# Performance work log

Hardware: AMD Instinct MI355X
Metric: run time of the kernel (lower is better)

Reference implementation:

```python
"""One layer of a bidirectional hybrid encoder trunk, followed by a final RMSNorm.

Inputs:  x (BATCH, SEQ, D_MODEL) float32 residual stream,
         p (DEPTH, BATCH, SEQ, 256) float32 per-layer input embeddings,
         plus per-layer parameters stacked along a leading DEPTH axis.
Output:  (BATCH, SEQ, D_MODEL).

Per layer:
  h = RMSNorm(x); u = h @ W_in, whose columns are split into
    [RWKV-7 group | differential-attention group | two branch gates].
  Branch A: bidirectional RWKV-7 time mixing (centred token shift, data-dependent
    decay, in-context learning rate a, vector-valued delta-rule state, one scan per
    direction with its own decay / a parameters, directions summed, per-head GroupNorm,
    bonus term, low-rank output gate) -> projected to D_MODEL.
  Branch B: non-causal differential attention (softmax(Q1K1) - lambda softmax(Q2K2)) V
    with partial rotary (first quarter of each head dim), per-head RMSNorm,
    (1 - lambda_init) scaling, swept over 128-query blocks -> projected to D_MODEL.
  merged = sigmoid(gate_A) * A + sigmoid(gate_B) * B; x += merged @ W_out.
  x += relu(RMSNorm(x) @ W1)^2 @ W2.
  x += sigmoid(RMSNorm(x) @ W_pg) * (p[i] @ W_pp).
"""
import math
import jax, jax.numpy as jnp
from jax import lax

D_MODEL = 1024
BATCH = 2
SEQ = 8192
DEPTH = 1

RWKV_HEAD_DIM = 64
RWKV_HEADS = D_MODEL // (2 * RWKV_HEAD_DIM)
RWKV_WIDTH = RWKV_HEADS * RWKV_HEAD_DIM
DECAY_LORA = 64
ICLR_LORA = 64
GATE_LORA = 128
GN_EPS = 64e-5
N_DIR = 2

DA_HEAD_DIM = 64
DA_HEADS = D_MODEL // (4 * DA_HEAD_DIM)
DA_V_DIM = 2 * DA_HEAD_DIM
DA_QK_WIDTH = DA_HEADS * 2 * DA_HEAD_DIM
DA_V_WIDTH = DA_HEADS * DA_V_DIM
SUBLN_EPS = 1e-5
Q_BLOCK = 128

ROPE_THETA = 500000.0
ROPE_DIM = DA_HEAD_DIM // 4

D_FF = 4 * D_MODEL
PLE_DIM = 256
N_BRANCH = 2
RMS_EPS = 1e-6

RWKV_COLS = 3 * RWKV_WIDTH + N_DIR * DECAY_LORA + N_DIR * ICLR_LORA + GATE_LORA
DA_COLS = 2 * DA_QK_WIDTH + DA_V_WIDTH
GATE_COLS = N_BRANCH * D_MODEL
IN_COLS = RWKV_COLS + DA_COLS + GATE_COLS


def rmsnorm(x, g, eps=RMS_EPS):
    xf = x.astype(jnp.float32)
    y = xf * lax.rsqrt(jnp.mean(xf * xf, axis=-1, keepdims=True) + eps)
    return (y * g.astype(jnp.float32)).astype(x.dtype)


def centred_shift(u, mu_prev, mu_next):
    up = jnp.pad(u, ((0, 0), (1, 1), (0, 0)))
    return u + mu_prev * (up[:, :-2] - u) + mu_next * (up[:, 2:] - u)


def rwkv7_scan(r, w, k, v, kk, a, reverse):
    B, S, H, N = r.shape

    def step(state, inp):
        r_t, w_t, k_t, v_t, kk_t, a_t = inp
        sa = jnp.einsum('bhij,bhj->bhi', state, -kk_t)
        state = (state * w_t[:, :, None, :]
                 + sa[..., None] * (kk_t * a_t)[:, :, None, :]
                 + v_t[..., None] * k_t[:, :, None, :])
        y_t = jnp.einsum('bhij,bhj->bhi', state, r_t)
        return state, y_t

    xs = tuple(jnp.moveaxis(t, 1, 0) for t in (r, w, k, v, kk, a))
    s0 = jnp.zeros((B, H, N, N), jnp.float32)
    _, ys = lax.scan(step, s0, xs, reverse=reverse)
    return jnp.moveaxis(ys, 0, 1)


def rwkv7_branch(u, mu_prev, mu_next, w0, w2, a0, a2, g2, k_k, k_a, r_k, ln_w, ln_b, w_o):
    f32 = jnp.float32
    B, S, _ = u.shape
    H, N, W = RWKV_HEADS, RWKV_HEAD_DIM, RWKV_WIDTH
    u = centred_shift(u, mu_prev, mu_next).astype(f32)
    o1, o2, o3 = W, 2 * W, 3 * W
    o4 = o3 + N_DIR * DECAY_LORA
    o5 = o4 + N_DIR * ICLR_LORA
    r = u[..., :o1]
    k = u[..., o1:o2]
    v = u[..., o2:o3]
    wd = u[..., o3:o4].reshape(B, S, N_DIR, DECAY_LORA)
    ad = u[..., o4:o5].reshape(B, S, N_DIR, ICLR_LORA)
    gd = u[..., o5:]

    w_log = -jax.nn.softplus(-(w0.astype(f32) + jnp.einsum('bsdr,drc->bsdc', jnp.tanh(wd), w2.astype(f32)))) - 0.5
    decay = jnp.exp(-jnp.exp(w_log)).reshape(B, S, N_DIR, H, N)
    a = jax.nn.sigmoid(a0.astype(f32) + jnp.einsum('bsdr,drc->bsdc', ad, a2.astype(f32))).reshape(B, S, N_DIR, H, N)
    g = jax.nn.sigmoid(gd) @ g2.astype(f32)

    kk = (k * k_k.astype(f32)).reshape(B, S, H, N)
    kk = kk / jnp.maximum(jnp.sqrt(jnp.sum(kk * kk, axis=-1, keepdims=True)), 1e-12)
    r_h = r.reshape(B, S, H, N)
    v_h = v.reshape(B, S, H, N)
    k_dir = k.reshape(B, S, 1, H, N) * (1.0 + (a - 1.0) * k_a.astype(f32).reshape(H, N))

    y = (rwkv7_scan(r_h, decay[:, :, 0], k_dir[:, :, 0], v_h, kk, a[:, :, 0], False)
         + rwkv7_scan(r_h, decay[:, :, 1], k_dir[:, :, 1], v_h, kk, a[:, :, 1], True))

    mean = jnp.mean(y, axis=-1, keepdims=True)
    var = jnp.mean(jnp.square(y - mean), axis=-1, keepdims=True)
    y = ((y - mean) * lax.rsqrt(var + GN_EPS)).reshape(B, S, W)
    y = y * ln_w.astype(f32) + ln_b.astype(f32)
    bonus = jnp.sum(jnp.sum(r_h[:, :, None] * k_dir * r_k.astype(f32), axis=-1, keepdims=True), axis=2) * v_h
    y = (y + bonus.reshape(B, S, W)) * g
    return (y @ w_o.astype(f32)).astype(w_o.dtype)


def rope_tables(S):
    pos = jnp.arange(S, dtype=jnp.float32)
    inv_freq = ROPE_THETA ** (-jnp.arange(0, ROPE_DIM, 2, dtype=jnp.float32) / ROPE_DIM)
    ang = pos[:, None] * inv_freq[None, :]
    return jnp.cos(ang), jnp.sin(ang)


def partial_rope(x, cos, sin):
    half = ROPE_DIM // 2
    c = cos[:, None, None, :]
    s = sin[:, None, None, :]
    x1 = x[..., :half].astype(jnp.float32)
    x2 = x[..., half:ROPE_DIM].astype(jnp.float32)
    rot = jnp.concatenate([x1 * c - x2 * s, x2 * c + x1 * s], axis=-1)
    return jnp.concatenate([rot.astype(x.dtype), x[..., ROPE_DIM:]], axis=-1)


def diff_attn_branch(u, lq1, lk1, lq2, lk2, subln_w, w_o, lambda_init):
    f32 = jnp.float32
    B, S, _ = u.shape
    H, DH, DV = DA_HEADS, DA_HEAD_DIM, DA_V_DIM
    q = u[..., :DA_QK_WIDTH].reshape(B, S, H, 2, DH)
    k = u[..., DA_QK_WIDTH:2 * DA_QK_WIDTH].reshape(B, S, H, 2, DH)
    v = u[..., 2 * DA_QK_WIDTH:].reshape(B, S, H, DV)
    cos, sin = rope_tables(S)
    q = partial_rope(q, cos, sin) * (DH ** -0.5)
    k = partial_rope(k, cos, sin)
    lam = (jnp.exp(jnp.sum(lq1.astype(f32) * lk1.astype(f32)))
           - jnp.exp(jnp.sum(lq2.astype(f32) * lk2.astype(f32))) + lambda_init)

    kt = k.transpose(0, 2, 3, 1, 4)
    vt = v.transpose(0, 2, 1, 3)
    n_blk = S // Q_BLOCK
    qb = q.reshape(B, n_blk, Q_BLOCK, H, 2, DH).transpose(1, 0, 3, 4, 2, 5)

    def block(q_blk):
        s = jnp.einsum('bhcqd,bhckd->bhcqk', q_blk, kt).astype(f32)
        pr = jax.nn.softmax(s, axis=-1)
        pd = pr[:, :, 0] - lam * pr[:, :, 1]
        return jnp.einsum('bhqk,bhkv->bhqv', pd.astype(vt.dtype), vt)

    o = lax.map(block, qb)
    o = o.transpose(1, 0, 3, 2, 4).reshape(B, S, H, DV).astype(f32)
    o = o * lax.rsqrt(jnp.mean(o * o, axis=-1, keepdims=True) + SUBLN_EPS)
    o = o * subln_w.astype(f32) * (1.0 - lambda_init)
    return o.reshape(B, S, DA_V_WIDTH).astype(w_o.dtype) @ w_o


def setup_inputs(seed: int = 0) -> dict:
    key = jax.random.key(seed)
    ks = iter(jax.random.split(key, 40))
    L, D, W = DEPTH, D_MODEL, RWKV_WIDTH
    f32 = jnp.float32

    def nrm(shape, scale):
        return jax.random.normal(next(ks), shape, f32) * scale

    def gain(shape):
        return 1.0 + 0.05 * jax.random.normal(next(ks), shape, f32)

    def unif(shape, lo, hi):
        return jax.random.uniform(next(ks), shape, f32, lo, hi)

    return {
        "x": nrm((BATCH, SEQ, D), 1.0),
        "p": nrm((DEPTH, BATCH, SEQ, PLE_DIM), 1.0),
        "norm_mix": gain((L, D)),
        "w_in": nrm((L, D, IN_COLS), D ** -0.5),
        "shift_mu_prev": unif((L, RWKV_COLS), 0.0, 0.5),
        "shift_mu_next": unif((L, RWKV_COLS), 0.0, 0.5),
        "rwkv_w0": unif((L, N_DIR, W), -6.0, 1.0),
        "rwkv_w2": nrm((L, N_DIR, DECAY_LORA, W), 0.1 * DECAY_LORA ** -0.5),
        "rwkv_a0": nrm((L, N_DIR, W), 0.5),
        "rwkv_a2": nrm((L, N_DIR, ICLR_LORA, W), 0.1 * ICLR_LORA ** -0.5),
        "rwkv_g2": nrm((L, GATE_LORA, W), GATE_LORA ** -0.5),
        "rwkv_k_k": 0.85 + 0.05 * jax.random.normal(next(ks), (L, W), f32),
        "rwkv_k_a": gain((L, W)),
        "rwkv_r_k": nrm((L, RWKV_HEADS, RWKV_HEAD_DIM), 0.1),
        "rwkv_ln_w": gain((L, W)),
        "rwkv_ln_b": nrm((L, W), 0.01),
        "rwkv_w_o": nrm((L, W, D), W ** -0.5),
        "da_lq1": nrm((L, DA_HEAD_DIM), 0.1),
        "da_lk1": nrm((L, DA_HEAD_DIM), 0.1),
        "da_lq2": nrm((L, DA_HEAD_DIM), 0.1),
        "da_lk2": nrm((L, DA_HEAD_DIM), 0.1),
        "da_subln_w": gain((L, DA_V_DIM)),
        "da_w_o": nrm((L, DA_V_WIDTH, D), DA_V_WIDTH ** -0.5),
        "w_out": nrm((L, D, D), D ** -0.5),
        "norm_ffn": gain((L, D)),
        "w_ff1": nrm((L, D, D_FF), D ** -0.5),
        "w_ff2": nrm((L, D_FF, D), D_FF ** -0.5),
        "norm_ple": gain((L, D)),
        "w_ple_gate": nrm((L, D, D), D ** -0.5),
        "w_ple_proj": nrm((L, PLE_DIM, D), PLE_DIM ** -0.5),
        "norm_final": gain((D,)),
    }


def reference(x, p, norm_mix, w_in, shift_mu_prev, shift_mu_next, rwkv_w0, rwkv_w2, rwkv_a0,
              rwkv_a2, rwkv_g2, rwkv_k_k, rwkv_k_a, rwkv_r_k, rwkv_ln_w, rwkv_ln_b, rwkv_w_o,
              da_lq1, da_lk1, da_lq2, da_lk2, da_subln_w, da_w_o, w_out, norm_ffn, w_ff1, w_ff2,
              norm_ple, w_ple_gate, w_ple_proj, norm_final):
    B, S, D = x.shape
    for i in range(DEPTH):
        lambda_init = 0.8 - 0.6 * math.exp(-0.3 * i)
        h = rmsnorm(x, norm_mix[i])
        u = h @ w_in[i]
        u_rwkv = u[..., :RWKV_COLS]
        u_da = u[..., RWKV_COLS:RWKV_COLS + DA_COLS]
        gates = jax.nn.sigmoid(u[..., RWKV_COLS + DA_COLS:].astype(jnp.float32)).reshape(B, S, N_BRANCH, D)
        y_a = rwkv7_branch(u_rwkv, shift_mu_prev[i], shift_mu_next[i], rwkv_w0[i], rwkv_w2[i],
                           rwkv_a0[i], rwkv_a2[i], rwkv_g2[i], rwkv_k_k[i], rwkv_k_a[i], rwkv_r_k[i],
                           rwkv_ln_w[i], rwkv_ln_b[i], rwkv_w_o[i])
        y_b = diff_attn_branch(u_da, da_lq1[i], da_lk1[i], da_lq2[i], da_lk2[i], da_subln_w[i],
                               da_w_o[i], lambda_init)
        merged = (gates[:, :, 0] * y_a.astype(jnp.float32)
                  + gates[:, :, 1] * y_b.astype(jnp.float32)).astype(x.dtype)
        x = x + merged @ w_out[i]
        h = rmsnorm(x, norm_ffn[i])
        x = x + jnp.square(jax.nn.relu(h @ w_ff1[i])) @ w_ff2[i]
        h = rmsnorm(x, norm_ple[i])
        x = x + jax.nn.sigmoid(h @ w_ple_gate[i]) * (p[i] @ w_ple_proj[i])
    return rmsnorm(x, norm_final)
```

## Files before the change

kernel.hip:

```cpp
#include <hip/hip_runtime.h>
#include <hip/hip_cooperative_groups.h>
#include <cstdio>
namespace cg = cooperative_groups;

#define DI __device__ __forceinline__
typedef __attribute__((ext_vector_type(8))) short bf16x8;
typedef __attribute__((ext_vector_type(4))) short s16x4;
typedef __attribute__((ext_vector_type(16))) float f32x16;
typedef unsigned short bf16_t;
typedef unsigned u32x4 __attribute__((ext_vector_type(4)));

#define MFMA32(a, b, c) __builtin_amdgcn_mfma_f32_32x32x16_bf16((a), (b), (c), 0, 0, 0)

constexpr int T = 16384;
constexpr int SEQ = 8192;
constexpr int DM = 1024;
constexpr int NTHREADS = 256;

constexpr size_t OFF_WIN = 0;
constexpr size_t OFF_W1 = 11272192;
constexpr size_t OFF_W2F = 19660800;
constexpr size_t OFF_WOUT = 28049408;
constexpr size_t OFF_WPG = 30146560;
constexpr size_t OFF_WPP = 32243712;
// ... 14 lines not shown
constexpr size_t OFF_YB = 250216448;
constexpr size_t OFF_KTMP = OFF_YB;
constexpr size_t OFF_YA = OFF_Q;
constexpr size_t OFF_MERGED = OFF_K;
constexpr size_t OFF_XB = OFF_S;
constexpr size_t OFF_HFF = OFF_S + 33554432;
constexpr size_t OFF_H0 = OFF_S + 7 * SLOT;

struct Params {
  const float* in[31];
  float* out;
  unsigned char* ws;
};

DI bf16_t f2bf(float x) {
  unsigned u = __float_as_uint(x);
  u += 0x7fffu + ((u >> 16) & 1u);
  return (bf16_t)(u >> 16);
}
DI float bf2f(unsigned b) { return __uint_as_float(b << 16); }
typedef __bf16 bf16x2v __attribute__((ext_vector_type(2)));
typedef float f32x2v __attribute__((ext_vector_type(2)));
DI unsigned pack2(float a, float b) {
  f32x2v f = {a, b};
  bf16x2v r = __builtin_convertvector(f, bf16x2v);
  return __builtin_bit_cast(unsigned, r);
}
DI uint2 pack4(float a, float b, float c, float d) { return make_uint2(pack2(a, b), pack2(c, d)); }
DI float4 unpack4(uint2 v) {
  return make_float4(bf2f(v.x & 0xffffu), bf2f(v.x >> 16), bf2f(v.y & 0xffffu), bf2f(v.y >> 16));
}
DI float sigmoidf_(float x) { return 1.0f / (1.0f + __expf(-x)); }
DI unsigned xb_xcc_id();
DI int otid() { int t = threadIdx.x; asm volatile("" : "+v"(t)); return t; }
DI int crow(int i, int hh) { return (i & 3) + 8 * (i >> 2) + 4 * hh; }

template <int CTRL>
DI float dpp_add(float p) {
  int q = __builtin_amdgcn_update_dpp(0, __float_as_int(p), CTRL, 0xf, 0xf, false);
  return p + __int_as_float(q);
}
DI float row16_sum(float p) {
  p = dpp_add<0x128>(p);
  p = dpp_add<0x124>(p);
  p = dpp_add<0x122>(p);
  p = dpp_add<0x121>(p);
  return p;
}
DI float xor32_sum(float v) {
  auto r = __builtin_amdgcn_permlane32_swap(__float_as_uint(v), __float_as_uint(v), false, false);
  return __uint_as_float(r[0]) + __uint_as_float(r[1]);
}
DI float xor32_max(float v) {
  auto r = __builtin_amdgcn_permlane32_swap(__float_as_uint(v), __float_as_uint(v), false, false);
  return fmaxf(__uint_as_float(r[0]), __uint_as_float(r[1]));
}
DI float half32_sum(float v) {
  v = row16_sum(v);
  auto r = __builtin_amdgcn_permlane16_swap(__float_as_uint(v), __float_as_uint(v), false, false);
  return __uint_as_float(r[0]) + __uint_as_float(r[1]);
}
DI float wave_sum(float v) { return xor32_sum(half32_sum(v)); }

constexpr int LDT = 72;
constexpr int LDC = 132;
constexpr int SMEM_BYTES = 2 * 2 * 128 * LDT * 2;

template <bool AF32, int PROBE = 0, bool PF2 = true>
DI void gemm_tile(f32x16 (&acc)[2][2], const void* __restrict__ Aptr, int lda,
                  const bf16_t* __restrict__ Bt, int ldb, int K, int m0, unsigned char* smem) {
  const int tid = otid(), lane = tid & 63, wave = tid >> 6;
  const int wm = wave >> 1, wn = wave & 1;
  bf16_t* As = (bf16_t*)smem;
  bf16_t* Bs = As + 2 * 128 * LDT;
  const int nk = K >> 6;
  const bf16_t* A16 = (const bf16_t*)Aptr;
  const float* A32 = (const float*)Aptr;
  const unsigned aoff32 = AF32 ? (unsigned)((tid >> 4) * lda + (tid & 15) * 4) : (unsigned)((tid >> 3) * lda + (tid & 7) * 8);
  const unsigned boff32 = (unsigned)((tid >> 3) * ldb + (tid & 7) * 8);
  const float* A32b = A32 + (size_t)m0 * lda;
  const bf16_t* A16b = A16 + (size_t)m0 * lda;
#define GL32(p, kt_) { \
    const float* ab_ = A32b + (kt_) * 64; \
    p##f0 = *(const float4*)(ab_ + (aoff32 + (unsigned)(0 * 16 * lda))); \
    p##f1 = *(const float4*)(ab_ + (aoff32 + (unsigned)(1 * 16 * lda))); \
    p##f2 = *(const float4*)(ab_ + (aoff32 + (unsigned)(2 * 16 * lda))); \
    p##f3 = *(const float4*)(ab_ + (aoff32 + (unsigned)(3 * 16 * lda))); \
    p##f4 = *(const float4*)(ab_ + (aoff32 + (unsigned)(4 * 16 * lda))); \
    p##f5 = *(const float4*)(ab_ + (aoff32 + (unsigned)(5 * 16 * lda))); \
    p##f6 = *(const float4*)(ab_ + (aoff32 + (unsigned)(6 * 16 * lda))); \
    p##f7 = *(const float4*)(ab_ + (aoff32 + (unsigned)(7 * 16 * lda))); \
    const bf16_t* bb_ = Bt + (kt_) * 64; \
    p##b0 = *(const uint4*)(bb_ + (boff32 + (unsigned)(0 * 32 * ldb))); \
    p##b1 = *(const uint4*)(bb_ + (boff32 + (unsigned)(1 * 32 * ldb))); \
    p##b2 = *(const uint4*)(bb_ + (boff32 + (unsigned)(2 * 32 * ldb))); \
    p##b3 = *(const uint4*)(bb_ + (boff32 + (unsigned)(3 * 32 * ldb))); }
#define GL16(p, kt_) { \
    const bf16_t* ab_ = A16b + (kt_) * 64; \
    p##a0 = *(const uint4*)(ab_ + (aoff32 + (unsigned)(0 * 32 * lda))); \
    p##a1 = *(const uint4*)(ab_ + (aoff32 + (unsigned)(1 * 32 * lda))); \
    p##a2 = *(const uint4*)(ab_ + (aoff32 + (unsigned)(2 * 32 * lda))); \
    p##a3 = *(const uint4*)(ab_ + (aoff32 + (unsigned)(3 * 32 * lda))); \
    const bf16_t* bb_ = Bt + (kt_) * 64; \
    p##b0 = *(const uint4*)(bb_ + (boff32 + (unsigned)(0 * 32 * ldb))); \
    p##b1 = *(const uint4*)(bb_ + (boff32 + (unsigned)(1 * 32 * ldb))); \
    p##b2 = *(const uint4*)(bb_ + (boff32 + (unsigned)(2 * 32 * ldb))); \
    p##b3 = *(const uint4*)(bb_ + (boff32 + (unsigned)(3 * 32 * ldb))); }
#define SW32(p, buf_) { \
    bf16_t* d_ = As + (buf_) * 128 * LDT + (tid >> 4) * LDT + (tid & 15) * 4; \
    *(uint2*)(d_ + 0 * 16 * LDT) = pack4(p##f0.x, p##f0.y, p##f0.z, p##f0.w); \
    *(uint2*)(d_ + 1 * 16 * LDT) = pack4(p##f1.x, p##f1.y, p##f1.z, p##f1.w); \
    *(uint2*)(d_ + 2 * 16 * LDT) = pack4(p##f2.x, p##f2.y, p##f2.z, p##f2.w); \
    *(uint2*)(d_ + 3 * 16 * LDT) = pack4(p##f3.x, p##f3.y, p##f3.z, p##f3.w); \
    *(uint2*)(d_ + 4 * 16 * LDT) = pack4(p##f4.x, p##f4.y, p##f4.z, p##f4.w); \
    *(uint2*)(d_ + 5 * 16 * LDT) = pack4(p##f5.x, p##f5.y, p##f5.z, p##f5.w); \
    *(uint2*)(d_ + 6 * 16 * LDT) = pack4(p##f6.x, p##f6.y, p##f6.z, p##f6.w); \
    *(uint2*)(d_ + 7 * 16 * LDT) = pack4(p##f7.x, p##f7.y, p##f7.z, p##f7.w); \
    bf16_t* d2_ = Bs + (buf_) * 128 * LDT + (tid >> 3) * LDT + (tid & 7) * 8; \
    *(uint4*)(d2_ + 0 * 32 * LDT) = p##b0; *(uint4*)(d2_ + 1 * 32 * LDT) = p##b1; \
    *(uint4*)(d2_ + 2 * 32 * LDT) = p##b2; *(uint4*)(d2_ + 3 * 32 * LDT) = p##b3; }
#define SW16(p, buf_) { \
    bf16_t* d_ = As + (buf_) * 128 * LDT + (tid >> 3) * LDT + (tid & 7) * 8; \
    *(uint4*)(d_ + 0 * 32 * LDT) = p##a0; *(uint4*)(d_ + 1 * 32 * LDT) = p##a1; \
    *(uint4*)(d_ + 2 * 32 * LDT) = p##a2; *(uint4*)(d_ + 3 * 32 * LDT) = p##a3; \
    bf16_t* d2_ = Bs + (buf_) * 128 * LDT + (tid >> 3) * LDT + (tid & 7) * 8; \
    *(uint4*)(d2_ + 0 * 32 * LDT) = p##b0; *(uint4*)(d2_ + 1 * 32 * LDT) = p##b1; \
    *(uint4*)(d2_ + 2 * 32 * LDT) = p##b2; *(uint4*)(d2_ + 3 * 32 * LDT) = p##b3; }
  auto compute = [&](int buf) __attribute__((always_inline)) {
    const bf16_t* as = As + buf * 128 * LDT + (wm * 64 + (lane & 31)) * LDT + (lane >> 5) * 8;
    const bf16_t* bs = Bs + buf * 128 * LDT + (wn * 64 + (lane & 31)) * LDT + (lane >> 5) * 8;
#pragma unroll
    for (int ks = 0; ks < 4; ++ks) {
      bf16x8 a0 = *(const bf16x8*)(as + ks * 16);
      bf16x8 a1 = *(const bf16x8*)(as + 32 * LDT + ks * 16);
      bf16x8 b0 = *(const bf16x8*)(bs + ks * 16);
      bf16x8 b1 = *(const bf16x8*)(bs + 32 * LDT + ks * 16);
      acc[0][0] = MFMA32(a0, b0, acc[0][0]);
      acc[0][1] = MFMA32(a0, b1, acc[0][1]);
      acc[1][0] = MFMA32(a1, b0, acc[1][0]);
      acc[1][1] = MFMA32(a1, b1, acc[1][1]);
    }
  };
  __syncthreads();
  if (AF32) {
    float4 sf0, sf1, sf2, sf3, sf4, sf5, sf6, sf7;
    uint4 sb0, sb1, sb2, sb3;
    GL32(s, 0);
    SW32(s, 0);
    __syncthreads();
#pragma unroll 1
    for (int kt = 0; kt < nk - 1; ++kt) {
      const int buf = kt & 1;
      GL32(s, kt + 1);
      __builtin_amdgcn_sched_barrier(0);
      compute(buf);
      SW32(s, buf ^ 1);
      __syncthreads();
    }
    compute((nk - 1) & 1);
    __syncthreads();
  } else if (!PF2) {
    uint4 pa0, pa1, pa2, pa3, pb0, pb1, pb2, pb3;
    GL16(p, 0);
    SW16(p, 0);
    __syncthreads();
#pragma unroll 1
    for (int kt = 0; kt < nk - 1; ++kt) {
      const int buf = kt & 1;
      GL16(p, kt + 1);
      __builtin_amdgcn_sched_barrier(0);
      compute(buf);
      SW16(p, buf ^ 1);
      __syncthreads();
    }
    compute((nk - 1) & 1);
    __syncthreads();
  } else {
    uint4 pa0, pa1, pa2, pa3, pb0, pb1, pb2, pb3;
    uint4 qa0, qa1, qa2, qa3, qb0, qb1, qb2, qb3;
    GL16(p, 0);
    if (nk > 1) GL16(q, 1);
    SW16(p, 0);
    __syncthreads();
    int kt = 0;
#pragma unroll 1
    for (; kt + 2 < nk; kt += 2) {
      GL16(p, kt + 2);
      __builtin_amdgcn_sched_barrier(0);
      compute(0);
      SW16(q, 1);
      __syncthreads();
      if (kt + 3 < nk) GL16(q, kt + 3);
      __builtin_amdgcn_sched_barrier(0);
      compute(1);
      SW16(p, 0);
      __syncthreads();
    }
    if (kt + 1 < nk) {
      compute(0);
      SW16(q, 1);
      __syncthreads();
      compute(1);
      __syncthreads();
    } else {
      compute(0);
      __syncthreads();
    }
  }
#undef GL32
#undef GL16
#undef SW32
#undef SW16
}

DI void zero_acc(f32x16 (&acc)[2][2]) {
#pragma unroll
  for (int a = 0; a < 2; ++a)
#pragma unroll
    for (int b = 0; b < 2; ++b)
#pragma unroll
      for (int i = 0; i < 16; ++i) acc[a][b][i] = 0.f;
}

DI void stage_acc(const f32x16 (&acc)[2][2], unsigned char* smem) {
  const int tid = otid(), lane = tid & 63, wave = tid >> 6;
  const int wm = wave >> 1, wn = wave & 1, hh = lane >> 5;
  float* Cs = (float*)smem;
#pragma unroll
  for (int mi = 0; mi < 2; ++mi)
#pragma unroll
    for (int ni = 0; ni < 2; ++ni)
#pragma unroll
      for (int i = 0; i < 16; ++i)
        Cs[(wm * 64 + mi * 32 + crow(i, hh)) * LDC + wn * 64 + ni * 32 + (lane & 31)] = acc[mi][ni][i];
  __syncthreads();
}

DI void gemm_tile256(f32x16 (&acc)[4][2], const bf16_t* __restrict__ A16, int lda,
                     const bf16_t* __restrict__ Bt, int ldb, int K, int m0, unsigned char* smem) {
  const int tid = otid(), lane = tid & 63, wave = tid >> 6;
  const int wm = wave >> 1, wn = wave & 1;
  bf16_t* As = (bf16_t*)smem;
  bf16_t* Bs = As + 256 * LDT;
  const int nk = K >> 6;
  const unsigned aoff32 = (unsigned)((tid >> 3) * lda + (tid & 7) * 8);
  const unsigned boff32 = (unsigned)((tid >> 3) * ldb + (tid & 7) * 8);
  const bf16_t* A16b = A16 + (size_t)m0 * lda;
  uint4 a0, a1, a2, a3, a4, a5, a6, a7, b0, b1, b2, b3;
#define GL256(kt_) { \
    const bf16_t* ab_ = A16b + (kt_) * 64; \
    a0 = *(const uint4*)(ab_ + (aoff32 + (unsigned)(0 * 32 * lda))); \
    a1 = *(const uint4*)(ab_ + (aoff32 + (unsigned)(1 * 32 * lda))); \
    a2 = *(const uint4*)(ab_ + (aoff32 + (unsigned)(2 * 32 * lda))); \
    a3 = *(const uint4*)(ab_ + (aoff32 + (unsigned)(3 * 32 * lda))); \
    a4 = *(const uint4*)(ab_ + (aoff32 + (unsigned)(4 * 32 * lda))); \
    a5 = *(const uint4*)(ab_ + (aoff32 + (unsigned)(5 * 32 * lda))); \
    a6 = *(const uint4*)(ab_ + (aoff32 + (unsigned)(6 * 32 * lda))); \
    a7 = *(const uint4*)(ab_ + (aoff32 + (unsigned)(7 * 32 * lda))); \
    const bf16_t* bb_ = Bt + (kt_) * 64; \
    b0 = *(const uint4*)(bb_ + (boff32 + (unsigned)(0 * 32 * ldb))); \
    b1 = *(const uint4*)(bb_ + (boff32 + (unsigned)(1 * 32 * ldb))); \
    b2 = *(const uint4*)(bb_ + (boff32 + (unsigned)(2 * 32 * ldb))); \
    b3 = *(const uint4*)(bb_ + (boff32 + (unsigned)(3 * 32 * ldb))); }
#define SW256() { \
    bf16_t* d_ = As + (tid >> 3) * LDT + (tid & 7) * 8; \
    *(uint4*)(d_ + 0 * 32 * LDT) = a0; *(uint4*)(d_ + 1 * 32 * LDT) = a1; \
    *(uint4*)(d_ + 2 * 32 * LDT) = a2; *(uint4*)(d_ + 3 * 32 * LDT) = a3; \
    *(uint4*)(d_ + 4 * 32 * LDT) = a4; *(uint4*)(d_ + 5 * 32 * LDT) = a5; \
    *(uint4*)(d_ + 6 * 32 * LDT) = a6; *(uint4*)(d_ + 7 * 32 * LDT) = a7; \
    bf16_t* d2_ = Bs + (tid >> 3) * LDT + (tid & 7) * 8; \
    *(uint4*)(d2_ + 0 * 32 * LDT) = b0; *(uint4*)(d2_ + 1 * 32 * LDT) = b1; \
    *(uint4*)(d2_ + 2 * 32 * LDT) = b2; *(uint4*)(d2_ + 3 * 32 * LDT) = b3; }
  auto compute = [&]() __attribute__((always_inline)) {
    const bf16_t* as = As + (wm * 128 + (lane & 31)) * LDT + (lane >> 5) * 8;
    const bf16_t* bs = Bs + (wn * 64 + (lane & 31)) * LDT + (lane >> 5) * 8;
#pragma unroll
    for (int ks = 0; ks < 4; ++ks) {
      bf16x8 fb0 = *(const bf16x8*)(bs + ks * 16);
      bf16x8 fb1 = *(const bf16x8*)(bs + 32 * LDT + ks * 16);
      bf16x8 fa0 = *(const bf16x8*)(as + ks * 16);
      bf16x8 fa1 = *(const bf16x8*)(as + 32 * LDT + ks * 16);
      bf16x8 fa2 = *(const bf16x8*)(as + 64 * LDT + ks * 16);
      bf16x8 fa3 = *(const bf16x8*)(as + 96 * LDT + ks * 16);
      acc[0][0] = MFMA32(fa0, fb0, acc[0][0]);
      acc[0][1] = MFMA32(fa0, fb1, acc[0][1]);
      acc[1][0] = MFMA32(fa1, fb0, acc[1][0]);
      acc[1][1] = MFMA32(fa1, fb1, acc[1][1]);
      acc[2][0] = MFMA32(fa2, fb0, acc[2][0]);
      acc[2][1] = MFMA32(fa2, fb1, acc[2][1]);
      acc[3][0] = MFMA32(fa3, fb0, acc[3][0]);
      acc[3][1] = MFMA32(fa3, fb1, acc[3][1]);
    }
  };
  __syncthreads();
  GL256(0);
  SW256();
  __syncthreads();
#pragma unroll 1
  for (int kt = 0; kt < nk - 1; ++kt) {
    GL256(kt + 1);
    __builtin_amdgcn_sched_barrier(0);
    compute();
    __syncthreads();
    SW256();
    __syncthreads();
  }
  compute();
  __syncthreads();
#undef GL256
#undef SW256
}

DI void zero_acc256(f32x16 (&acc)[4][2]) {
#pragma unroll
  for (int a = 0; a < 4; ++a)
#pragma unroll
    for (int b = 0; b < 2; ++b)
#pragma unroll
      for (int i = 0; i < 16; ++i) acc[a][b][i] = 0.f;
}

DI void stage_half(const f32x16 (&acc)[4][2], int hsel, unsigned char* smem) {
  const int tid = otid(), lane = tid & 63, wave = tid >> 6;
  const int wm = wave >> 1, wn = wave & 1, hh = lane >> 5;
  float* Cs = (float*)smem;
  if (wm == hsel) {
#pragma unroll
    for (int mi = 0; mi < 4; ++mi)
#pragma unroll
      for (int ni = 0; ni < 2; ++ni)
#pragma unroll
        for (int i = 0; i < 16; ++i)
          Cs[(mi * 32 + crow(i, hh)) * LDC + wn * 64 + ni * 32 + (lane & 31)] = acc[mi][ni][i];
  }
  __syncthreads();
}

DI void transpose_job(const float* __restrict__ src, bf16_t* __restrict__ dst, int K, int N,
                      const float* __restrict__ sc, int local, float* tile) {
  const int tid = otid();
  const int ntn = N >> 6;
  const int tk = local / ntn, tn = local - tk * ntn;
#pragma unroll
  for (int i = 0; i < 16; ++i) {
    int r = (tid >> 6) + 4 * i;
    float v = src[(size_t)(tk * 64 + r) * N + tn * 64 + (tid & 63)];
// ... 3 lines not shown
  __syncthreads();
#pragma unroll
  for (int i = 0; i < 16; ++i) {
    int n = (tid >> 6) + 4 * i;
    dst[(size_t)(tn * 64 + n) * K + tk * 64 + (tid & 63)] = f2bf(tile[(tid & 63) * 65 + n]);
  }
  __syncthreads();
}

constexpr int NT_EARLY = 1376 + 16 + 16;
constexpr int NT_LATE = 1024 + 1024 + 256 + 256 + 64 + 128 + 128 + 16;
DI void transpose_early(const Params& P, int l, float* tile) {
  unsigned char* ws = P.ws;
  if (l < 1376) { transpose_job(P.in[3], (bf16_t*)(ws + OFF_WIN), 1024, 5504, P.in[2], l, tile); return; }
  l -= 1376;
  if (l < 16) { int d = l >> 3; transpose_job(P.in[7] + d * 64 * 512, (bf16_t*)(ws + OFF_W2T) + d * 512 * 64, 64, 512, nullptr, l & 7, tile); return; }
  l -= 16;
  { int d = l >> 3; transpose_job(P.in[9] + d * 64 * 512, (bf16_t*)(ws + OFF_A2T) + d * 512 * 64, 64, 512, nullptr, l & 7, tile); }
}
DI void transpose_late(const Params& P, int l, float* tile) {
  unsigned char* ws = P.ws;
  if (l < 1024) { transpose_job(P.in[25], (bf16_t*)(ws + OFF_W1), 1024, 4096, P.in[24], l, tile); return; }
  l -= 1024;
  if (l < 1024) { transpose_job(P.in[26], (bf16_t*)(ws + OFF_W2F), 4096, 1024, nullptr, l, tile); return; }
  l -= 1024;
  if (l < 256) { transpose_job(P.in[23], (bf16_t*)(ws + OFF_WOUT), 1024, 1024, nullptr, l, tile); return; }
  l -= 256;
  if (l < 256) { transpose_job(P.in[28], (bf16_t*)(ws + OFF_WPG), 1024, 1024, P.in[27], l, tile); return; }
  l -= 256;
  if (l < 64) { transpose_job(P.in[29], (bf16_t*)(ws + OFF_WPP), 256, 1024, nullptr, l, tile); return; }
  l -= 64;
  if (l < 128) { transpose_job(P.in[16], (bf16_t*)(ws + OFF_WOA), 512, 1024, nullptr, l, tile); return; }
  l -= 128;
  if (l < 128) { transpose_job(P.in[22], (bf16_t*)(ws + OFF_WOB), 512, 1024, nullptr, l, tile); return; }
  l -= 128;
  transpose_job(P.in[10], (bf16_t*)(ws + OFF_G2T), 128, 512, nullptr, l, tile);
}

DI void phase_prep(const Params& P, unsigned char* smem) {
  float* tile = (float*)smem;
  unsigned char* ws = P.ws;
  const int tid = otid(), lane = tid & 63, wave = tid >> 6;
  for (int w = blockIdx.x; w < NT_EARLY; w += gridDim.x) transpose_early(P, w, tile);
  float* small = (float*)(ws + OFF_SMALL);
  const float* x = P.in[0];
  for (int row = blockIdx.x * 4 + wave; row < T; row += gridDim.x * 4) {
    float s = 0.f;
#pragma unroll
    for (int i = 0; i < 4; ++i) {
      float4 v = *(const float4*)(x + (size_t)row * DM + (lane + 64 * i) * 4);
      s += v.x * v.x + v.y * v.y + v.z * v.z + v.w * v.w;
      *(uint2*)((bf16_t*)(ws + OFF_H0) + (size_t)row * DM + (lane + 64 * i) * 4) = pack4(v.x, v.y, v.z, v.w);
    }
    s = wave_sum(s);
    if (lane == 0) small[row] = rsqrtf(s * (1.0f / 1024.0f) + 1e-6f);
  }
  for (int i = blockIdx.x * NTHREADS + tid; i < 3 * T + 64; i += gridDim.x * NTHREADS) small[T + i] = 0.f;
}

__device__ __constant__ float c_invf[8] = {1.0f, 0.19392274474868576f, 0.03760603093086393f, 0.007292664737217109f,
                                           0.001414213562373095f, 0.0002742481756762073f, 5.318295896944988e-05f,
                                           1.031338537721246e-05f};

DI void rope_sincos(float ang, float& c, float& s) {
  float n = rintf(ang * 0.15915494309189535f);
  float r = fmaf(-n, 6.2831855f, ang);
  r = fmaf(-n, -1.7484555e-07f, r);
  s = __sinf(r);
  c = __cosf(r);
}

DI void phase_p1(const Params& P, unsigned char* smem) {
  unsigned char* ws = P.ws;
  const int tid = otid();
  const float* x = P.in[0];
  const bf16_t* WinT = (const bf16_t*)(ws + OFF_WIN);
  const float* rstd0 = (const float*)(ws + OFF_SMALL);
  bf16_t* UR = (bf16_t*)P.out;
  bf16_t* Qb = (bf16_t*)(ws + OFF_Q);
  bf16_t* Kb = (bf16_t*)(ws + OFF_K);
  bf16_t* Vt = (bf16_t*)(ws + OFF_VT);
  const float* Cs = (const float*)smem;
  constexpr float QSCALE = 0.18033688011112042f;
  const bool xmap = (gridDim.x == 512);
  for (int tile = blockIdx.x; tile < (xmap ? 512 * 7 : 128 * 27); tile += gridDim.x) {
    int nt, mt;
    if (xmap) {
      const int x = tile & 7, j = tile >> 3;
      if (j >= 432) continue;
      int ml;
      if (j < 384) { const int s = j >> 6, q = j & 63; nt = (s >> 1) * 8 + (q >> 3); ml = (s & 1) * 8 + (q & 7); }
      else { const int r = j - 384; nt = 24 + (r >> 4); ml = r & 15; }
      mt = x * 16 + ml;
    } else {
      nt = tile % 27; mt = tile / 27;
    }
    const int m0 = mt * 128;
    f32x16 acc[2][2];
    zero_acc(acc);
    gemm_tile<false>(acc, (const bf16_t*)(ws + OFF_H0), DM, WinT + (size_t)nt * 128 * DM, DM, DM, m0, smem);
    stage_acc(acc, smem);
    const int b = m0 >> 13;
    if (nt >= 15 && nt < 23) {
      float* Cw = (float*)smem;
#pragma unroll 2
      for (int it = 0; it < 8; ++it) {
        const int idx = tid + 256 * it;
        const int fi = idx & 7, hl = (idx >> 3) & 1, row = idx >> 4;
        const int pos = (m0 + row) & (SEQ - 1);
        float c, s;
        rope_sincos((float)pos * c_invf[fi], c, s);
        float* p1 = Cw + row * LDC + hl * 64 + fi;
        const float x1 = p1[0], x2 = p1[8];
        p1[0] = x1 * c - x2 * s;
        p1[8] = x2 * c + x1 * s;
      }
      __syncthreads();
    }
    if (nt < 23) {
#pragma unroll 4
      for (int it = 0; it < 16; ++it) {
        int idx = tid + 256 * it, row = idx >> 5, c4 = (idx & 31) * 4;
        int grow = m0 + row;
        float rs = rstd0[grow];
        float4 v = *(const float4*)(Cs + row * LDC + c4);
        v.x *= rs; v.y *= rs; v.z *= rs; v.w *= rs;
        if (nt < 15) {
          *(uint2*)(UR + (size_t)grow * 1920 + nt * 128 + c4) = pack4(v.x, v.y, v.z, v.w);
        } else {
          const bool isq = nt < 19;
          const int hc = (nt - (isq ? 15 : 19)) * 2 + (c4 >> 6);
          const int d = c4 & 63;
          const int pos = grow & (SEQ - 1);
          if (isq) { v.x *= QSCALE; v.y *= QSCALE; v.z *= QSCALE; v.w *= QSCALE; }
          bf16_t* dst = (isq ? Qb : Kb) + ((size_t)(b * 8 + hc) * SEQ + pos) * 64 + d;
          *(uint2*)dst = pack4(v.x, v.y, v.z, v.w);
        }
      }
    } else {
      const int h = nt - 23;
      const int s0 = m0 & (SEQ - 1);
#pragma unroll 2
      for (int it = 0; it < 8; ++it) {
        int idx = tid + 256 * it, dv = idx & 127, rg = idx >> 7;
        float vals[8];
#pragma unroll
        for (int j = 0; j < 8; ++j) vals[j] = Cs[(rg * 8 + j) * LDC + dv] * rstd0[m0 + rg * 8 + j];
        uint4 o;
        o.x = pack2(vals[0], vals[1]); o.y = pack2(vals[2], vals[3]);
        o.z = pack2(vals[4], vals[5]); o.w = pack2(vals[6], vals[7]);
        *(uint4*)(Vt + ((size_t)(b * 4 + h) * 128 + dv) * SEQ + s0 + rg * 8) = o;
      }
    }
  }
}

DI void phase_e1(const Params& P) {
  unsigned char* ws = P.ws;
  const int tid = otid(), lane = tid & 63, wave = tid >> 6;
  const bf16_t* UR = (const bf16_t*)P.out;
  const float* mup = P.in[4];
  const float* mun = P.in[5];
  const float* k_k = P.in[11];
  bf16_t* R = (bf16_t*)(ws + OFF_S);
  bf16_t* V = R + (size_t)T * 512;
  bf16_t* NKK = V + (size_t)T * 512;
  bf16_t* KT = (bf16_t*)(ws + OFF_KTMP);
  bf16_t* AWD = (bf16_t*)(ws + OFF_AWD);
  bf16_t* AAD = (bf16_t*)(ws + OFF_AAD);
  bf16_t* AGD = (bf16_t*)(ws + OFF_AGD);
  const float4 zero4 = make_float4(0.f, 0.f, 0.f, 0.f);
  for (int g = blockIdx.x * 4 + wave; g < T / 8; g += gridDim.x * 4) {
    const int t0 = g * 8;
#pragma unroll
    for (int i = 0; i < 8; ++i) {
      const int c = 4 * lane + 256 * i;
      if (c < 1920) {
        const float4 mp = *(const float4*)(mup + c);
        const float4 mn = *(const float4*)(mun + c);
        float4 kk4 = zero4;
        if (i == 2 || i == 3) kk4 = *(const float4*)(k_k + (c - 512));
        const bf16_t* up_ = UR + (size_t)t0 * 1920 + c;
        float4 prv = ((t0 & (SEQ - 1)) > 0) ? unpack4(*(const uint2*)(up_ - 1920)) : zero4;
        float4 u = unpack4(*(const uint2*)(up_));
#pragma unroll
        for (int tt = 0; tt < 8; ++tt) {
          const int t = t0 + tt;
          const float4 un = ((t & (SEQ - 1)) < SEQ - 1) ? unpack4(*(const uint2*)(up_ + (size_t)(tt + 1) * 1920)) : zero4;
          float4 s;
          s.x = u.x + mp.x * (prv.x - u.x) + mn.x * (un.x - u.x);
          s.y = u.y + mp.y * (prv.y - u.y) + mn.y * (un.y - u.y);
          s.z = u.z + mp.z * (prv.z - u.z) + mn.z * (un.z - u.z);
          s.w = u.w + mp.w * (prv.w - u.w) + mn.w * (un.w - u.w);
          if (i < 2) {
            *(uint2*)(R + (size_t)t * 512 + c) = pack4(s.x, s.y, s.z, s.w);
          } else if (i < 4) {
            const int cc = c - 512;
            float4 q = make_float4(s.x * kk4.x, s.y * kk4.y, s.z * kk4.z, s.w * kk4.w);
            float ss = q.x * q.x + q.y * q.y + q.z * q.z + q.w * q.w;
            ss = row16_sum(ss);
            float inv = -1.0f / fmaxf(sqrtf(ss), 1e-12f);
            *(uint2*)(KT + (size_t)t * 512 + cc) = pack4(s.x, s.y, s.z, s.w);
            *(uint2*)(NKK + (size_t)t * 512 + cc) = pack4(q.x * inv, q.y * inv, q.z * inv, q.w * inv);
          } else if (i < 6) {
            *(uint2*)(V + (size_t)t * 512 + (c - 1024)) = pack4(s.x, s.y, s.z, s.w);
          } else if (c < 1664) {
            float4 o;
            o.x = 1.f - 2.f / (1.f + __expf(2.f * s.x)); o.y = 1.f - 2.f / (1.f + __expf(2.f * s.y));
            o.z = 1.f - 2.f / (1.f + __expf(2.f * s.z)); o.w = 1.f - 2.f / (1.f + __expf(2.f * s.w));
            *(uint2*)(AWD + (size_t)t * 128 + (c - 1536)) = pack4(o.x, o.y, o.z, o.w);
          } else if (c < 1792) {
            *(uint2*)(AAD + (size_t)t * 128 + (c - 1664)) = pack4(s.x, s.y, s.z, s.w);
          } else {
            *(uint2*)(AGD + (size_t)t * 128 + (c - 1792)) =
                pack4(sigmoidf_(s.x), sigmoidf_(s.y), sigmoidf_(s.z), sigmoidf_(s.w));
          }
          prv = u;
          u = un;
        }
      }
    }
  }
}

DI void phase_lora(const Params& P, unsigned char* smem) {
  unsigned char* ws = P.ws;
  const int tid = otid();
  const float* Cs = (const float*)smem;
  bf16_t* Sb = (bf16_t*)(ws + OFF_S);
  const bf16_t* NKK = Sb + 2 * (size_t)T * 512;
  const bf16_t* KT = (const bf16_t*)(ws + OFF_KTMP);
  const float* w0 = P.in[6];
  const float* a0 = P.in[8];
  const float* k_a = P.in[12];
  for (int item = blockIdx.x; item < 128 * 16; item += gridDim.x) {
    const int kind = item & 3, nt = (item >> 2) & 3, mt = item >> 4;
// ... 133 lines not shown
        f2 t = S01 * (f2){cur.nk.x, cur.nk.y};
        t = S23 * (f2){cur.nk.z, cur.nk.w} + t;
        f2 qy = S01 * (f2){rprev.x, rprev.y};
        qy = S23 * (f2){rprev.z, rprev.w} + qy;
        float p = t.x + t.y;
        float y = qy.x + qy.y;
        f2 vv = {cur.v, cur.v};
        f2 u01 = vv * (f2){cur.kd.x, cur.kd.y};
        f2 u23 = vv * (f2){cur.kd.z, cur.kd.w};
        p = dpp_add<0x128>(p); y = dpp_add<0x128>(y);
        p = dpp_add<0x124>(p); y = dpp_add<0x124>(y);
        p = dpp_add<0x122>(p); y = dpp_add<0x122>(y);
        p = dpp_add<0x121>(p); y = dpp_add<0x121>(y);
        f2 pp = {p, p};
        u01 = pp * (f2){cur.bb.x, cur.bb.y} + u01;
        u23 = pp * (f2){cur.bb.z, cur.bb.w} + u23;
        S01 = S01 * (f2){cur.w4.x, cur.w4.y} + u01;
        S23 = S23 * (f2){cur.w4.z, cur.w4.w} + u23;
        if (j == 0) {
          ysel = (cg == 15) ? y : ysel;
          if (c > 0) {
            const int n = (c - 1) * 16 + cg;
            const int t_ = DIR ? (SEQ - 1 - n) : n;
            Y[(tokbase + t_) * 512 + h * 64 + row] = (bf16_t)(pack2(ysel, 0.f) & 0xffffu);
          }
        } else {
          ysel = (cg == j - 1) ? y : ysel;
        }
        rprev = cur.r4;
        q0 = q1;
        q1 = q2;
      }
      __syncthreads();
    }
    {
      f2 qy = S01 * (f2){rprev.x, rprev.y};
      qy = S23 * (f2){rprev.z, rprev.w} + qy;
      float y = qy.x + qy.y;
      y = row16_sum(y);
      ysel = (cg == 15) ? y : ysel;
      const int n = (NCH - 1) * 16 + cg;
      const int t_ = DIR ? (SEQ - 1 - n) : n;
      Y[(tokbase + t_) * 512 + h * 64 + row] = (bf16_t)(pack2(ysel, 0.f) & 0xffffu);
    }
  }
}

constexpr int KLD = 72;
constexpr int VLD = 68;

DI void attn_item(const Params& P, int item, unsigned char* smem, float lam) {
  unsigned char* ws = P.ws;
  const int tid = otid(), lane = tid & 63, wave = tid >> 6;
  const int hh = lane >> 5;
  const int qb = item & 63, h = (item >> 6) & 3, b = item >> 8;
  const int q0 = qb * 128 + wave * 32;
  bf16_t* Ks = (bf16_t*)smem;
  bf16_t* Vs = Ks + 2 * 64 * KLD;
  const bf16_t* Qg = (const bf16_t*)(ws + OFF_Q);
  const bf16_t* Kg = (const bf16_t*)(ws + OFF_K);
  const bf16_t* Vp = (const bf16_t*)(ws + OFF_VT) + (size_t)(b * 4 + h) * 128 * SEQ;
  const float* subln = P.in[21];
  bf16_t* YB = (bf16_t*)(ws + OFF_YB);
#pragma unroll 1
  for (int ci = 0; ci < 2; ++ci) {
    const int hc = h * 2 + (1 - ci);
    const bf16_t* Qp = Qg + ((size_t)(b * 8 + hc) * SEQ + q0 + (lane & 31)) * 64 + hh * 8;
    bf16x8 qf[4];
#pragma unroll
    for (int ks = 0; ks < 4; ++ks) qf[ks] = *(const bf16x8*)(Qp + ks * 16);
    const bf16_t* Kp = Kg + (size_t)(b * 8 + hc) * SEQ * 64;
    f32x16 o[4];
#pragma unroll
    for (int mt = 0; mt < 4; ++mt)
#pragma unroll
      for (int i = 0; i < 16; ++i) o[mt][i] = 0.f;
    float m_run = 0.f, l_run = 0.f;
    uint4 kr0, kr1, vr0, vr1, vr2, vr3;
    const unsigned koff32 = (unsigned)((tid >> 3) * 64 + (tid & 7) * 8);
    const unsigned voff32 = (unsigned)((tid >> 3) * SEQ + (tid & 7) * 8);
    auto glk = [&](int kt) __attribute__((always_inline)) {
      const bf16_t* kb_ = Kp + kt * 4096;
      kr0 = *(const uint4*)(kb_ + koff32);
      kr1 = *(const uint4*)(kb_ + (koff32 + 2048u));
    };
    auto glv = [&](int kt) __attribute__((always_inline)) {
      const bf16_t* vb_ = Vp + kt * 64;
      vr0 = *(const uint4*)(vb_ + voff32);
      vr1 = *(const uint4*)(vb_ + (voff32 + (unsigned)(32 * SEQ)));
      vr2 = *(const uint4*)(vb_ + (voff32 + (unsigned)(64 * SEQ)));
      vr3 = *(const uint4*)(vb_ + (voff32 + (unsigned)(96 * SEQ)));
    };
    const int sw_r = tid >> 3, sw_p = (tid & 7) * 8;
    auto swv = [&](bf16_t* dst, uint4 v) __attribute__((always_inline)) {
      *(uint2*)(dst) = make_uint2(v.x, v.y);
      *(uint2*)(dst + 4) = make_uint2(v.z, v.w);
    };
    auto sw = [&](int buf) __attribute__((always_inline)) {
      bf16_t* kd = Ks + buf * 64 * KLD + sw_r * KLD + sw_p;
      *(uint4*)(kd) = kr0;
      *(uint4*)(kd + 32 * KLD) = kr1;
      bf16_t* vd = Vs + buf * 128 * VLD + sw_r * VLD + sw_p;
      swv(vd, vr0);
      swv(vd + 32 * VLD, vr1);
      swv(vd + 64 * VLD, vr2);
      swv(vd + 96 * VLD, vr3);
    };
    __syncthreads();
    glk(0);
    glv(0);
    sw(0);
    __syncthreads();
#pragma unroll 1
    for (int kt = 0; kt < 128; ++kt) {
      const int buf = kt & 1;
      const bf16_t* kb = Ks + buf * 64 * KLD + (lane & 31) * KLD + hh * 8;
      const bf16x8 ka0 = *(const bf16x8*)(kb + 0), ka1 = *(const bf16x8*)(kb + 16);
      const bf16x8 ka2 = *(const bf16x8*)(kb + 32), ka3 = *(const bf16x8*)(kb + 48);
      if (kt + 1 < 128) glk(kt + 1);
      __builtin_amdgcn_sched_barrier(0);
      f32x16 st0, st1;
      const bf16x8 kc0 = *(const bf16x8*)(kb + 32 * KLD + 0), kc1 = *(const bf16x8*)(kb + 32 * KLD + 16);
      const bf16x8 kc2 = *(const bf16x8*)(kb + 32 * KLD + 32), kc3 = *(const bf16x8*)(kb + 32 * KLD + 48);
      __builtin_amdgcn_sched_barrier(0);
      if (__any(m_run != 0.f)) {
        const float ninit = -m_run;
#pragma unroll
        for (int i = 0; i < 16; ++i) { st0[i] = ninit; st1[i] = ninit; }
        st0 = MFMA32(ka0, qf[0], st0);
        st0 = MFMA32(ka1, qf[1], st0);
        st0 = MFMA32(ka2, qf[2], st0);
        st0 = MFMA32(ka3, qf[3], st0);
        st1 = MFMA32(kc0, qf[0], st1);
        st1 = MFMA32(kc1, qf[1], st1);
        st1 = MFMA32(kc2, qf[2], st1);
        st1 = MFMA32(kc3, qf[3], st1);
      } else {
        f32x16 z;
#pragma unroll
        for (int i = 0; i < 16; ++i) z[i] = 0.f;
        st0 = MFMA32(ka0, qf[0], z);
        st0 = MFMA32(ka1, qf[1], st0);
        st0 = MFMA32(ka2, qf[2], st0);
        st0 = MFMA32(ka3, qf[3], st0);
        st1 = MFMA32(kc0, qf[0], z);
        st1 = MFMA32(kc1, qf[1], st1);
        st1 = MFMA32(kc2, qf[2], st1);
        st1 = MFMA32(kc3, qf[3], st1);
      }
      const bf16_t* vb = Vs + buf * 128 * VLD + (lane & 31) * VLD + hh * 4;
      s16x4 vl0 = *(const s16x4*)(vb + 0 * 32 * VLD), vh0 = *(const s16x4*)(vb + 0 * 32 * VLD + 8);
      s16x4 vl1 = *(const s16x4*)(vb + 1 * 32 * VLD), vh1 = *(const s16x4*)(vb + 1 * 32 * VLD + 8);
      s16x4 vl2 = *(const s16x4*)(vb + 2 * 32 * VLD), vh2 = *(const s16x4*)(vb + 2 * 32 * VLD + 8);
      s16x4 vl3 = *(const s16x4*)(vb + 3 * 32 * VLD), vh3 = *(const s16x4*)(vb + 3 * 32 * VLD + 8);
      if (kt + 1 < 128) glv(kt + 1);
      __builtin_amdgcn_sched_barrier(0);
      float mx = st0[0];
#pragma unroll
      for (int i = 0; i < 16; ++i) { mx = fmaxf(mx, st0[i]); mx = fmaxf(mx, st1[i]); }
      mx = xor32_max(mx);
      const bool first = (kt == 0);
      if (__any(mx > 40.0f) || (first && __any(mx < -40.0f))) {
        const float delta = first ? mx : fmaxf(mx, 0.f);
        const float alpha = first ? 1.0f : __builtin_amdgcn_exp2f(-delta);
        m_run += delta;
        l_run *= alpha;
#pragma unroll
        for (int i = 0; i < 16; ++i) { st0[i] -= delta; st1[i] -= delta; }
#pragma unroll
        for (int mt = 0; mt < 4; ++mt)
#pragma unroll
          for (int i = 0; i < 16; ++i) o[mt][i] *= alpha;
      }
      float ps = 0.f;
// ... 574 lines not shown
```

Baseline: 2.053 ms.

## Use 256-row GEMM tiles for the input projection and restructure load addressing

```diff
diff --git a/kernel.hip b/kernel.hip
--- a/kernel.hip
+++ b/kernel.hip
@@ -120,30 +120,30 @@
   const bf16_t* A16b = A16 + (size_t)m0 * lda;
 #define GL32(p, kt_) { \
     const float* ab_ = A32b + (kt_) * 64; \
-    p##f0 = *(const float4*)(ab_ + (aoff32 + (unsigned)(0 * 16 * lda))); \
-    p##f1 = *(const float4*)(ab_ + (aoff32 + (unsigned)(1 * 16 * lda))); \
-    p##f2 = *(const float4*)(ab_ + (aoff32 + (unsigned)(2 * 16 * lda))); \
-    p##f3 = *(const float4*)(ab_ + (aoff32 + (unsigned)(3 * 16 * lda))); \
-    p##f4 = *(const float4*)(ab_ + (aoff32 + (unsigned)(4 * 16 * lda))); \
-    p##f5 = *(const float4*)(ab_ + (aoff32 + (unsigned)(5 * 16 * lda))); \
-    p##f6 = *(const float4*)(ab_ + (aoff32 + (unsigned)(6 * 16 * lda))); \
-    p##f7 = *(const float4*)(ab_ + (aoff32 + (unsigned)(7 * 16 * lda))); \
+    p##f0 = *(const float4*)((ab_ + 0 * 16 * lda) + aoff32); \
+    p##f1 = *(const float4*)((ab_ + 1 * 16 * lda) + aoff32); \
+    p##f2 = *(const float4*)((ab_ + 2 * 16 * lda) + aoff32); \
+    p##f3 = *(const float4*)((ab_ + 3 * 16 * lda) + aoff32); \
+    p##f4 = *(const float4*)((ab_ + 4 * 16 * lda) + aoff32); \
+    p##f5 = *(const float4*)((ab_ + 5 * 16 * lda) + aoff32); \
+    p##f6 = *(const float4*)((ab_ + 6 * 16 * lda) + aoff32); \
+    p##f7 = *(const float4*)((ab_ + 7 * 16 * lda) + aoff32); \
     const bf16_t* bb_ = Bt + (kt_) * 64; \
-    p##b0 = *(const uint4*)(bb_ + (boff32 + (unsigned)(0 * 32 * ldb))); \
-    p##b1 = *(const uint4*)(bb_ + (boff32 + (unsigned)(1 * 32 * ldb))); \
-    p##b2 = *(const uint4*)(bb_ + (boff32 + (unsigned)(2 * 32 * ldb))); \
-    p##b3 = *(const uint4*)(bb_ + (boff32 + (unsigned)(3 * 32 * ldb))); }
+    p##b0 = *(const uint4*)((bb_ + 0 * 32 * ldb) + boff32); \
+    p##b1 = *(const uint4*)((bb_ + 1 * 32 * ldb) + boff32); \
+    p##b2 = *(const uint4*)((bb_ + 2 * 32 * ldb) + boff32); \
+    p##b3 = *(const uint4*)((bb_ + 3 * 32 * ldb) + boff32); }
 #define GL16(p, kt_) { \
     const bf16_t* ab_ = A16b + (kt_) * 64; \
-    p##a0 = *(const uint4*)(ab_ + (aoff32 + (unsigned)(0 * 32 * lda))); \
-    p##a1 = *(const uint4*)(ab_ + (aoff32 + (unsigned)(1 * 32 * lda))); \
-    p##a2 = *(const uint4*)(ab_ + (aoff32 + (unsigned)(2 * 32 * lda))); \
-    p##a3 = *(const uint4*)(ab_ + (aoff32 + (unsigned)(3 * 32 * lda))); \
+    p##a0 = *(const uint4*)((ab_ + 0 * 32 * lda) + aoff32); \
+    p##a1 = *(const uint4*)((ab_ + 1 * 32 * lda) + aoff32); \
+    p##a2 = *(const uint4*)((ab_ + 2 * 32 * lda) + aoff32); \
+    p##a3 = *(const uint4*)((ab_ + 3 * 32 * lda) + aoff32); \
     const bf16_t* bb_ = Bt + (kt_) * 64; \
-    p##b0 = *(const uint4*)(bb_ + (boff32 + (unsigned)(0 * 32 * ldb))); \
-    p##b1 = *(const uint4*)(bb_ + (boff32 + (unsigned)(1 * 32 * ldb))); \
-    p##b2 = *(const uint4*)(bb_ + (boff32 + (unsigned)(2 * 32 * ldb))); \
-    p##b3 = *(const uint4*)(bb_ + (boff32 + (unsigned)(3 * 32 * ldb))); }
+    p##b0 = *(const uint4*)((bb_ + 0 * 32 * ldb) + boff32); \
+    p##b1 = *(const uint4*)((bb_ + 1 * 32 * ldb) + boff32); \
+    p##b2 = *(const uint4*)((bb_ + 2 * 32 * ldb) + boff32); \
+    p##b3 = *(const uint4*)((bb_ + 3 * 32 * ldb) + boff32); }
 #define SW32(p, buf_) { \
     bf16_t* d_ = As + (buf_) * 128 * LDT + (tid >> 4) * LDT + (tid & 15) * 4; \
     *(uint2*)(d_ + 0 * 16 * LDT) = pack4(p##f0.x, p##f0.y, p##f0.z, p##f0.w); \
@@ -287,19 +287,19 @@
   uint4 a0, a1, a2, a3, a4, a5, a6, a7, b0, b1, b2, b3;
 #define GL256(kt_) { \
     const bf16_t* ab_ = A16b + (kt_) * 64; \
-    a0 = *(const uint4*)(ab_ + (aoff32 + (unsigned)(0 * 32 * lda))); \
-    a1 = *(const uint4*)(ab_ + (aoff32 + (unsigned)(1 * 32 * lda))); \
-    a2 = *(const uint4*)(ab_ + (aoff32 + (unsigned)(2 * 32 * lda))); \
-    a3 = *(const uint4*)(ab_ + (aoff32 + (unsigned)(3 * 32 * lda))); \
-    a4 = *(const uint4*)(ab_ + (aoff32 + (unsigned)(4 * 32 * lda))); \
-    a5 = *(const uint4*)(ab_ + (aoff32 + (unsigned)(5 * 32 * lda))); \
-    a6 = *(const uint4*)(ab_ + (aoff32 + (unsigned)(6 * 32 * lda))); \
-    a7 = *(const uint4*)(ab_ + (aoff32 + (unsigned)(7 * 32 * lda))); \
+    a0 = *(const uint4*)((ab_ + 0 * 32 * lda) + aoff32); \
+    a1 = *(const uint4*)((ab_ + 1 * 32 * lda) + aoff32); \
+    a2 = *(const uint4*)((ab_ + 2 * 32 * lda) + aoff32); \
+    a3 = *(const uint4*)((ab_ + 3 * 32 * lda) + aoff32); \
+    a4 = *(const uint4*)((ab_ + 4 * 32 * lda) + aoff32); \
+    a5 = *(const uint4*)((ab_ + 5 * 32 * lda) + aoff32); \
+    a6 = *(const uint4*)((ab_ + 6 * 32 * lda) + aoff32); \
+    a7 = *(const uint4*)((ab_ + 7 * 32 * lda) + aoff32); \
     const bf16_t* bb_ = Bt + (kt_) * 64; \
-    b0 = *(const uint4*)(bb_ + (boff32 + (unsigned)(0 * 32 * ldb))); \
-    b1 = *(const uint4*)(bb_ + (boff32 + (unsigned)(1 * 32 * ldb))); \
-    b2 = *(const uint4*)(bb_ + (boff32 + (unsigned)(2 * 32 * ldb))); \
-    b3 = *(const uint4*)(bb_ + (boff32 + (unsigned)(3 * 32 * ldb))); }
+    b0 = *(const uint4*)((bb_ + 0 * 32 * ldb) + boff32); \
+    b1 = *(const uint4*)((bb_ + 1 * 32 * ldb) + boff32); \
+    b2 = *(const uint4*)((bb_ + 2 * 32 * ldb) + boff32); \
+    b3 = *(const uint4*)((bb_ + 3 * 32 * ldb) + boff32); }
 #define SW256() { \
     bf16_t* d_ = As + (tid >> 3) * LDT + (tid & 7) * 8; \
     *(uint4*)(d_ + 0 * 32 * LDT) = a0; *(uint4*)(d_ + 1 * 32 * LDT) = a1; \
@@ -469,24 +469,7 @@
   bf16_t* Vt = (bf16_t*)(ws + OFF_VT);
   const float* Cs = (const float*)smem;
   constexpr float QSCALE = 0.18033688011112042f;
-  const bool xmap = (gridDim.x == 512);
-  for (int tile = blockIdx.x; tile < (xmap ? 512 * 7 : 128 * 27); tile += gridDim.x) {
-    int nt, mt;
-    if (xmap) {
-      const int x = tile & 7, j = tile >> 3;
-      if (j >= 432) continue;
-      int ml;
-      if (j < 384) { const int s = j >> 6, q = j & 63; nt = (s >> 1) * 8 + (q >> 3); ml = (s & 1) * 8 + (q & 7); }
-      else { const int r = j - 384; nt = 24 + (r >> 4); ml = r & 15; }
-      mt = x * 16 + ml;
-    } else {
-      nt = tile % 27; mt = tile / 27;
-    }
-    const int m0 = mt * 128;
-    f32x16 acc[2][2];
-    zero_acc(acc);
-    gemm_tile<false>(acc, (const bf16_t*)(ws + OFF_H0), DM, WinT + (size_t)nt * 128 * DM, DM, DM, m0, smem);
-    stage_acc(acc, smem);
+  auto epi = [&](int m0, int nt) __attribute__((always_inline)) {
     const int b = m0 >> 13;
     if (nt >= 15 && nt < 23) {
       float* Cw = (float*)smem;
@@ -539,6 +522,32 @@
         *(uint4*)(Vt + ((size_t)(b * 4 + h) * 128 + dv) * SEQ + s0 + rg * 8) = o;
       }
     }
+  };
+#pragma unroll 1
+  for (int ta = blockIdx.x; ta < 1536; ta += gridDim.x) {
+    const int x = ta & 7, j = ta >> 3, q = j & 63;
+    const int nt = (j >> 6) * 8 + (q >> 3), mt = x * 8 + (q & 7);
+    const int m0 = mt * 256;
+    f32x16 acc[4][2];
+    zero_acc256(acc);
+    gemm_tile256(acc, (const bf16_t*)(ws + OFF_H0), DM, WinT + (size_t)nt * 128 * DM, DM, DM, m0, smem);
+#pragma unroll 1
+    for (int hsel = 0; hsel < 2; ++hsel) {
+      stage_half(acc, hsel, smem);
+      epi(m0 + hsel * 128, nt);
+      __syncthreads();
+    }
+  }
+#pragma unroll 1
+  for (int tb = blockIdx.x; tb < 384; tb += gridDim.x) {
+    const int x = tb & 7, j = tb >> 3;
+    const int nt = 24 + (j >> 4), mt = x * 16 + (j & 15);
+    const int m0 = mt * 128;
+    f32x16 acc[2][2];
+    zero_acc(acc);
+    gemm_tile<false>(acc, (const bf16_t*)(ws + OFF_H0), DM, WinT + (size_t)nt * 128 * DM, DM, DM, m0, smem);
+    stage_acc(acc, smem);
+    epi(m0, nt);
   }
 }
 
@@ -838,14 +847,14 @@
     auto glk = [&](int kt) __attribute__((always_inline)) {
       const bf16_t* kb_ = Kp + kt * 4096;
       kr0 = *(const uint4*)(kb_ + koff32);
-      kr1 = *(const uint4*)(kb_ + (koff32 + 2048u));
+      kr1 = *(const uint4*)((kb_ + 2048) + koff32);
     };
     auto glv = [&](int kt) __attribute__((always_inline)) {
       const bf16_t* vb_ = Vp + kt * 64;
       vr0 = *(const uint4*)(vb_ + voff32);
-      vr1 = *(const uint4*)(vb_ + (voff32 + (unsigned)(32 * SEQ)));
-      vr2 = *(const uint4*)(vb_ + (voff32 + (unsigned)(64 * SEQ)));
-      vr3 = *(const uint4*)(vb_ + (voff32 + (unsigned)(96 * SEQ)));
+      vr1 = *(const uint4*)((vb_ + 32 * SEQ) + voff32);
+      vr2 = *(const uint4*)((vb_ + 64 * SEQ) + voff32);
+      vr3 = *(const uint4*)((vb_ + 96 * SEQ) + voff32);
     };
     const int sw_r = tid >> 3, sw_p = (tid & 7) * 8;
     auto swv = [&](bf16_t* dst, uint4 v) __attribute__((always_inline)) {
```

Result: no change. 2.031 ms (-1.1%).
